# Performance work log

Hardware: AMD Instinct MI355X
Metric: run time of the kernel (lower is better)

## Reference

```python
"""Two-layer hybrid decoder trunk with parallel gated token mixers (Griffin-style merge).

Each layer computes:
  h = RMSNorm(x)
  one combined input projection of h, column-partitioned into
    A: short gated convolution (B, C, x_in)
    B: multi-scale retention, chunkwise-recurrent form (q, k, v, swish gate)
    C: chunked causal spatial-gating MLP (u, v)
    D: multi-head latent attention (compressed q, compressed kv, decoupled rotary key)
    per-branch, per-channel sigmoid merge gates (4 x D_MODEL)
  each branch output (width 512) -> its own D_MODEL-wide branch projection,
  merged = sum_i sigmoid(gate_i) * branch_i, x += merged @ W_out
  x += SwiGLU(RMSNorm(x))
then a final RMSNorm.

Inputs: x (BATCH, SEQ, D_MODEL) float32, positions (BATCH, SEQ) int32, per-layer weights
stacked on a leading DEPTH axis. Output: (BATCH, SEQ, D_MODEL).
All mixers are causal: position t only reads positions <= t.
"""
import jax
import jax.numpy as jnp
from jax import lax
import numpy as np

D_MODEL = 1024
BATCH = 16
SEQ = 2048
DEPTH = 2

N_BRANCH = 4
BRANCH_W = 512
EPS = 1e-6
ROPE_THETA = 10000.0
CHUNK = 128

CONV_DIM = 512
CONV_W = 3
RET_HEADS = 4
RET_DK = 64
RET_DV = 128
SG_DIM = 512
SG_GROUPS = 4
SG_GROUP_DIM = SG_DIM // SG_GROUPS
MLA_HEADS = 8
MLA_NOPE = 64
MLA_ROPE = 32
MLA_V = 64
MLA_Q_RANK = 384
MLA_KV_RANK = 256
Q_BLOCK = 128
D_FF = ((8 * D_MODEL // 3 + 255) // 256) * 256

SPLIT_SIZES = (CONV_DIM, CONV_DIM, CONV_DIM,
               RET_HEADS * RET_DK, RET_HEADS * RET_DK, RET_HEADS * RET_DV, RET_HEADS * RET_DV,
               SG_DIM, SG_DIM,
               MLA_Q_RANK, MLA_KV_RANK, MLA_ROPE,
               N_BRANCH * D_MODEL)
N_IN = int(sum(SPLIT_SIZES))
SPLIT_POINTS = tuple(int(v) for v in np.cumsum(SPLIT_SIZES)[:-1])


def rms_norm(x, g):
    xf = x.astype(jnp.float32)
    y = xf * lax.rsqrt(jnp.mean(xf * xf, axis=-1, keepdims=True) + EPS)
    return (y * g.astype(jnp.float32)).astype(x.dtype)


def ln_plain(x):
    xf = x.astype(jnp.float32)
    mu = jnp.mean(xf, axis=-1, keepdims=True)
    var = jnp.mean(jnp.square(xf - mu), axis=-1, keepdims=True)
    return (xf - mu) * lax.rsqrt(var + EPS)


def layer_norm(x, g, b):
    return (ln_plain(x) * g.astype(jnp.float32) + b.astype(jnp.float32)).astype(x.dtype)


def rope_tables(positions, dim):
    inv = ROPE_THETA ** (-jnp.arange(0, dim, 2, dtype=jnp.float32) / dim)
    ang = positions.astype(jnp.float32)[..., None] * inv
    return jnp.cos(ang), jnp.sin(ang)


def apply_rope(x, cos, sin):
    c = cos[:, :, None, :]
    s = sin[:, :, None, :]
    x1, x2 = jnp.split(x, 2, axis=-1)
    out = jnp.concatenate([x1 * c - x2 * s, x1 * s + x2 * c], axis=-1)
    return out.astype(x.dtype)


def causal_conv(x, w):
    seq = x.shape[1]
    xp = jnp.pad(x, ((0, 0), (CONV_W - 1, 0), (0, 0)))
    return sum(w[i] * xp[:, i:i + seq] for i in range(CONV_W))


def retention(q, k, v, cos, sin):
    bsz, seq = q.shape[0], q.shape[1]
    n_chunks = seq // CHUNK
    q = apply_rope(q, cos, sin)
    k = apply_rope(k, cos, sin) * (RET_DK ** -0.5)
    q = q.reshape(bsz, n_chunks, CHUNK, RET_HEADS, RET_DK)
    k = k.reshape(bsz, n_chunks, CHUNK, RET_HEADS, RET_DK)
    v = v.reshape(bsz, n_chunks, CHUNK, RET_HEADS, RET_DV)
    log_gamma = jnp.log1p(-jnp.exp2(-5.0 - jnp.arange(RET_HEADS, dtype=jnp.float32)))
    idx = jnp.arange(CHUNK, dtype=jnp.float32)
    diff = idx[:, None] - idx[None, :]
    decay = jnp.where(diff >= 0, jnp.exp(jnp.maximum(diff, 0.0)[None] * log_gamma[:, None, None]), 0.0)
    scores = jnp.einsum('bnihd,bnjhd->bnhij', q, k) * decay
    o_inner = jnp.einsum('bnhij,bnjhe->bnihe', scores, v)
    zeta = jnp.exp((CHUNK - 1 - idx)[:, None] * log_gamma[None, :])
    xi = jnp.exp((idx + 1.0)[:, None] * log_gamma[None, :])
    chunk_decay = jnp.exp(CHUNK * log_gamma)
    kv = jnp.einsum('bnjhd,bnjhe,jh->nbhde', k, v, zeta).astype(jnp.float32)

    def step(state, kv_n):
        return chunk_decay[None, :, None, None] * state + kv_n, state

    init = jnp.zeros((bsz, RET_HEADS, RET_DK, RET_DV), jnp.float32)
    _, prev_states = lax.scan(step, init, kv)
    o_cross = jnp.einsum('bnihd,nbhde,ih->bnihe', q, prev_states, xi)
    o = ln_plain(o_inner + o_cross).astype(v.dtype)
    return o.reshape(bsz, seq, RET_HEADS * RET_DV)


def spatial_gating(u, v, ln_g, ln_b, ws, bs):
    bsz, seq = u.shape[0], u.shape[1]
    n_chunks = seq // CHUNK
    v = layer_norm(v, ln_g, ln_b).reshape(bsz, n_chunks, CHUNK, SG_GROUPS, SG_GROUP_DIM)
    w = jnp.tril(ws)
    s = jnp.einsum('gij,bnjgd->bnigd', w, v) + bs.T[None, None, :, :, None]
    return u * s.reshape(bsz, seq, SG_DIM)


def mla(c_q, c_kv, k_pe, q_norm, w_uq, kv_norm, w_ukv, cos, sin):
    bsz, seq = c_q.shape[0], c_q.shape[1]
    q = (rms_norm(c_q, q_norm) @ w_uq).reshape(bsz, seq, MLA_HEADS, MLA_NOPE + MLA_ROPE)
    q_nope, q_pe = q[..., :MLA_NOPE], apply_rope(q[..., MLA_NOPE:], cos, sin)
    kv = (rms_norm(c_kv, kv_norm) @ w_ukv).reshape(bsz, seq, MLA_HEADS, MLA_NOPE + MLA_V)
    k_nope, v = kv[..., :MLA_NOPE], kv[..., MLA_NOPE:]
    k_pe = apply_rope(k_pe[:, :, None, :], cos, sin)[:, :, 0]
    scale = (MLA_NOPE + MLA_ROPE) ** -0.5
    outs = []
    for blk in range(seq // Q_BLOCK):
        q0 = blk * Q_BLOCK
        kend = q0 + Q_BLOCK
        s = (jnp.einsum('bqhd,bkhd->bhqk', q_nope[:, q0:kend], k_nope[:, :kend])
             + jnp.einsum('bqhd,bkd->bhqk', q_pe[:, q0:kend], k_pe[:, :kend]))
        s = s.astype(jnp.float32) * scale
        mask = jnp.arange(kend)[None, :] <= (q0 + jnp.arange(Q_BLOCK))[:, None]
        s = jnp.where(mask, s, jnp.float32(-1e30))
        p = jax.nn.softmax(s, axis=-1).astype(v.dtype)
        outs.append(jnp.einsum('bhqk,bkhd->bqhd', p, v[:, :kend]))
    o = jnp.concatenate(outs, axis=1)
    return o.reshape(bsz, seq, MLA_HEADS * MLA_V)


def hybrid_layer(x, cos_r, sin_r, cos_m, sin_m, norm_mix, w_in, b_gate, conv_w,
                 sg_ln_g, sg_ln_b, sg_ws, sg_b, mla_q_norm, mla_w_uq, mla_kv_norm, mla_w_ukv,
                 w_branch, w_out, norm_ffn, w_ffn_in, w_ffn_out):
    bsz, seq = x.shape[0], x.shape[1]
    h = rms_norm(x, norm_mix)
    proj = h @ w_in
    (a_b, a_c, a_x, r_q, r_k, r_v, r_g, s_u, s_v,
     m_cq, m_ckv, m_kpe, gate_logits) = jnp.split(proj, SPLIT_POINTS, axis=-1)
    y_a = a_b * causal_conv(a_c * a_x, conv_w)
    y_r = jax.nn.silu(r_g) * retention(
        r_q.reshape(bsz, seq, RET_HEADS, RET_DK), r_k.reshape(bsz, seq, RET_HEADS, RET_DK),
        r_v.reshape(bsz, seq, RET_HEADS, RET_DV), cos_r, sin_r)
    y_s = spatial_gating(jax.nn.gelu(s_u), jax.nn.gelu(s_v), sg_ln_g, sg_ln_b, sg_ws, sg_b)
    y_m = mla(m_cq, m_ckv, m_kpe, mla_q_norm, mla_w_uq, mla_kv_norm, mla_w_ukv, cos_m, sin_m)
    gates = jax.nn.sigmoid(gate_logits.reshape(bsz, seq, N_BRANCH, D_MODEL) + b_gate)
    merged = sum(gates[:, :, i] * (y @ w_branch[i]) for i, y in enumerate((y_a, y_r, y_s, y_m)))
    x = x + merged @ w_out
    g, u = jnp.split(rms_norm(x, norm_ffn) @ w_ffn_in, 2, axis=-1)
    return x + (jax.nn.silu(g) * u) @ w_ffn_out


def setup_inputs(seed: int = 0) -> dict:
    key = jax.random.key(seed)
    ks = jax.random.split(key, 24)
    f32 = jnp.float32

    def nrm(k, shape, scale):
        return jax.random.normal(k, shape, f32) * scale

    def gain(k, shape):
        return 1.0 + 0.02 * jax.random.normal(k, shape, f32)

    offsets = jax.random.randint(ks[1], (BATCH, 1), 0, 4096, dtype=jnp.int32)
    positions = offsets + jnp.arange(SEQ, dtype=jnp.int32)[None, :]
    return {
        'x': jax.random.normal(ks[0], (BATCH, SEQ, D_MODEL), f32),
        'positions': positions,
        'norm_mix': gain(ks[2], (DEPTH, D_MODEL)),
        'w_in': nrm(ks[3], (DEPTH, D_MODEL, N_IN), D_MODEL ** -0.5),
        'b_gate': nrm(ks[4], (DEPTH, N_BRANCH, D_MODEL), 0.02),
        'conv_w': nrm(ks[5], (DEPTH, CONV_W, CONV_DIM), CONV_W ** -0.5),
        'sg_ln_g': gain(ks[6], (DEPTH, SG_DIM)),
        'sg_ln_b': nrm(ks[7], (DEPTH, SG_DIM), 0.02),
        'sg_ws': nrm(ks[8], (DEPTH, SG_GROUPS, CHUNK, CHUNK), CHUNK ** -0.5),
        'sg_b': gain(ks[9], (DEPTH, SG_GROUPS, CHUNK)),
        'mla_q_norm': gain(ks[10], (DEPTH, MLA_Q_RANK)),
        'mla_w_uq': nrm(ks[11], (DEPTH, MLA_Q_RANK, MLA_HEADS * (MLA_NOPE + MLA_ROPE)), MLA_Q_RANK ** -0.5),
        'mla_kv_norm': gain(ks[12], (DEPTH, MLA_KV_RANK)),
        'mla_w_ukv': nrm(ks[13], (DEPTH, MLA_KV_RANK, MLA_HEADS * (MLA_NOPE + MLA_V)), MLA_KV_RANK ** -0.5),
        'w_branch': nrm(ks[14], (DEPTH, N_BRANCH, BRANCH_W, D_MODEL), BRANCH_W ** -0.5),
        'w_out': nrm(ks[15], (DEPTH, D_MODEL, D_MODEL), D_MODEL ** -0.5),
        'norm_ffn': gain(ks[16], (DEPTH, D_MODEL)),
        'w_ffn_in': nrm(ks[17], (DEPTH, D_MODEL, 2 * D_FF), D_MODEL ** -0.5),
        'w_ffn_out': nrm(ks[18], (DEPTH, D_FF, D_MODEL), D_FF ** -0.5),
        'final_norm': gain(ks[19], (D_MODEL,)),
    }


def reference(x, positions, norm_mix, w_in, b_gate, conv_w, sg_ln_g, sg_ln_b, sg_ws, sg_b,
              mla_q_norm, mla_w_uq, mla_kv_norm, mla_w_ukv, w_branch, w_out, norm_ffn,
              w_ffn_in, w_ffn_out, final_norm):
    cos_r, sin_r = rope_tables(positions, RET_DK)
    cos_m, sin_m = rope_tables(positions, MLA_ROPE)
    for l in range(DEPTH):
        x = hybrid_layer(x, cos_r, sin_r, cos_m, sin_m, norm_mix[l], w_in[l], b_gate[l], conv_w[l],
                         sg_ln_g[l], sg_ln_b[l], sg_ws[l], sg_b[l], mla_q_norm[l], mla_w_uq[l],
                         mla_kv_norm[l], mla_w_ukv[l], w_branch[l], w_out[l], norm_ffn[l],
                         w_ffn_in[l], w_ffn_out[l])
    return rms_norm(x, final_norm)
```

## Files before the change

kernel.hip:

```cpp
#include <hip/hip_runtime.h>
#include <hip/hip_cooperative_groups.h>
#include <cstdio>
#include <cstdint>
namespace cg = cooperative_groups;

#define LAS __attribute__((address_space(3)))
#define PG8_LAS __attribute__((address_space(3)))
typedef unsigned short bf16_t;
typedef short bf16x8 __attribute__((ext_vector_type(8)));
typedef float f32x4 __attribute__((ext_vector_type(4)));
typedef float f32x2 __attribute__((ext_vector_type(2)));
typedef unsigned u32x4 __attribute__((ext_vector_type(4)));
typedef unsigned u32x2 __attribute__((ext_vector_type(2)));

constexpr int DM = 1024, SEQ = 2048, NBATCH = 16, MTOT = NBATCH * SEQ, MH = MTOT / 2, NIN = 8864, DFF = 2816, NLAYER = 2;
constexpr int LDP = 3584;
constexpr int PC_AB = 0, PC_CX = 512, PC_RQ = 1024, PC_RK = 1280, PC_RV = 1536, PC_RG = 2048, PC_SU = 2560, PC_SV = 3072;
constexpr int NA_PHYS = 4864;
constexpr float EPS = 1e-6f;
constexpr float QSCALE = 0.10206207261596577f * 1.4426950408889634f;

__device__ __forceinline__ float bf2f(unsigned b) { return __uint_as_float(b << 16); }
__device__ __forceinline__ float bflo(unsigned w) { return __uint_as_float(w << 16); }
__device__ __forceinline__ float bfhi(unsigned w) { return __uint_as_float(w & 0xffff0000u); }
// ... 458 lines not shown
                }
                s = quad_reduce(s);
                if (fq == 0) ssq[(size_t)row * 16 + u.pn * 4 + wc] = s;
                asm volatile("" ::: "memory");
            }
    }
};

struct EpiFfnIn {
    static constexpr bool PERM = true, AFTER_DRAIN = false, SEG = false;
    static constexpr int TABLES = 1;
    const float* ssq; const LAS float* rsl; bf16_t* act;
    __device__ __forceinline__ void operator()(const f32x4 (&acc)[2][2][4][2], const Unit& u, int wr, int wc, int fr, int fq) const {
        const int lc0 = wc * 32 + 8 * fq;
        int rl0 = wr * 64 + fr; asm volatile("" : "+v"(rl0));
        const int rowbase = u.pm * BM + rl0; const LAS float* rsu = rsl + u.idx * 256 + rl0;
#pragma unroll
        for (int ai = 0; ai < 2; ++ai)
#pragma unroll
            for (int m = 0; m < 4; ++m) {
                const int row = rowbase + ai * HALF + m * 16;
                const float rs = rsu[ai * HALF + m * 16];
                bf16_t* dst = act + (size_t)row * DFF + 128 * u.pn + (lc0 >> 1);
#pragma unroll
                for (int bj = 0; bj < 2; ++bj) {
                    const f32x4 g = acc[ai][bj][m][0] * rs, uu = acc[ai][bj][m][1] * rs; const f32x4 o = silu4(g) * uu;
                    u32x2 w; w.x = cvt_pk_bf16(o[0], o[1]); w.y = cvt_pk_bf16(o[2], o[3]); *(u32x2*)(dst + bj * 64) = w;
                }
            }
    }
};

template <class Epi> __device__ __forceinline__ void run_gemm(LAS unsigned char* lds, const bf16_t* A, int lda, const bf16_t* Bt, int ldb, int K, int N, const Epi& E, int M = MH) {
    asm volatile("" : "+s"(lda), "+s"(ldb), "+s"(K), "+s"(N), "+s"(M));
    pg8::Gemm g{A, Bt, lda, ldb, K}; pg8::StaticOrder S; S.init(M, N, (int)gridDim.x, (int)blockIdx.x);
    if constexpr (Epi::TABLES >= 1) { fill_rs_table(lds, E.ssq, S); if constexpr (Epi::TABLES == 2) fill_gate_bias(lds, E.bgate, S); __syncthreads(); }
    pg8::gemm_phase<Epi, pg8::StaticOrder, true, true>(lds, g, S, E);
}

enum { MAP_NAT = 0, MAP_INA = 1, MAP_GATE = 2, MAP_UQ = 3, MAP_UKV = 4, MAP_FI = 5 };
__device__ __forceinline__ int pair8(int p, int half) { const int q = p >> 3, j = p & 7; return (j < 4) ? (4 * q + j) : (half + 4 * q + (j - 4)); }
__device__ __forceinline__ int map_col(int id, int n) {
    switch (id) {
    case MAP_INA:
        if (n < 512) return n;
        if (n < 1536) { const int c = n - 512, q = c >> 3, j = c & 7; return (j < 4) ? (512 + 4 * q + j) : (1024 + 4 * q + (j - 4)); }
        if (n < 2048) { const int c = n - 1536, base = (c >> 8) ? 1792 : 1536, cc = c & 255, h = cc >> 6; return base + 64 * h + pair8(cc & 63, 32); }
        if (n < 4096) return n;
        if (n < 4608) { const int c = n - 4096; if (c < 384) return 4096 + c; if (c < 416) return 4736 + pair8(c - 384, 16); return -1; }
        return 4480 + (n - 4608);
    case MAP_GATE: return 4768 + n;
    case MAP_UQ: { const int h = n / 96, c = n % 96; return (c < 64) ? (96 * h + c) : (96 * h + 64 + pair8(c - 64, 16)); }
    case MAP_UKV: { const int h = (n & 511) >> 6, d = n & 63; return 128 * h + d + ((n >= 512) ? 64 : 0); }
    case MAP_FI: { const int q = n >> 3, j = n & 7; return (j < 4) ? (4 * q + j) : (DFF + 4 * q + (j - 4)); }
    default: return n;
    }
}
__device__ __forceinline__ void transpose_item(const float* W, int K, int Nsrc, const float* ksc, bf16_t* WT, int mapid, int nblk, LAS float* scr, int item, int lane) {
    const int kb = item / nblk, nb = item % nblk, k0 = 64 * kb, n0 = 32 * nb;
    const int sc = map_col(mapid, n0 + (lane & 31));
    float tv[32];
#pragma unroll
    for (int i = 0; i < 32; ++i) { const int kk = 2 * i + (lane >> 5); tv[i] = (sc >= 0) ? W[(size_t)(k0 + kk) * Nsrc + sc] : 0.f; }
#pragma unroll
    for (int i = 0; i < 32; ++i) { const int kk = 2 * i + (lane >> 5); float v = tv[i]; if (ksc) v *= ksc[k0 + kk]; scr[kk * 33 + (lane & 31)] = v; }
    asm volatile("s_waitcnt lgkmcnt(0)" ::: "memory");
    const int c = lane & 7;
#pragma unroll
    for (int j = 0; j < 4; ++j) { const int n = (lane >> 3) + 8 * j; const LAS float* s = scr + (8 * c) * 33 + n;
        u32x4 o; o.x = cvt_pk_bf16(s[0 * 33], s[1 * 33]); o.y = cvt_pk_bf16(s[2 * 33], s[3 * 33]); o.z = cvt_pk_bf16(s[4 * 33], s[5 * 33]); o.w = cvt_pk_bf16(s[6 * 33], s[7 * 33]);
        *(u32x4*)(WT + (size_t)(n0 + n) * K + k0 + 8 * c) = o; }
    asm volatile("s_waitcnt lgkmcnt(0)" ::: "memory");
}

constexpr size_t WO_INA = 0, WO_GATE = WO_INA + (size_t)4864 * 1024, WO_UQ = WO_GATE + (size_t)4096 * 1024, WO_UKV = WO_UQ + (size_t)768 * 384, WO_BR = WO_UKV + (size_t)1024 * 256,
                 WO_OUT = WO_BR + (size_t)1024 * 2048, WO_FI = WO_OUT + (size_t)1024 * 1024, WO_FO = WO_FI + (size_t)5632 * 1024, WL_ELEMS = WO_FO + (size_t)1024 * 2816;
constexpr size_t OFF_W = 0, OFF_XB = OFF_W + 2 * WL_ELEMS * 2, OFF_SSQ = OFF_XB + (size_t)MTOT * 1024 * 2, OFF_TAB = OFF_SSQ + (size_t)MTOT * 16 * 4, OFF_PG = OFF_TAB + (size_t)MTOT * 96 * 4,
                 OFF_CQ = OFF_PG + (size_t)4 * MH * 1024 * 2, OFF_CKV = OFF_CQ + (size_t)MH * 512 * 2, OFF_SQQ = OFF_CKV + (size_t)MH * 256 * 2, OFF_SQKV = OFF_SQQ + (size_t)MH * 8 * 4,
                 OFF_Q = OFF_SQKV + (size_t)MH * 4 * 4, OFF_KV = OFF_Q + (size_t)MH * 768 * 2, OFF_Y = OFF_KV + (size_t)MH * 1024 * 2, OFF_RVT = OFF_Y + (size_t)MH * 2048 * 2, OFF_BAR = OFF_RVT + (size_t)MH * 512 * 2, OFF_RKT = OFF_BAR + 16384, OFF_KVT = OFF_RKT + (size_t)MH * 256 * 2, OFF_RQKG = OFF_KVT + (size_t)512 * 128 * 64 * 4, OFF_END = OFF_RQKG + (size_t)MH * 1024 * 2;
static_assert(OFF_XB % 256 == 0 && OFF_END <= (size_t)536870912 && OFF_PG + (size_t)MTOT * DFF * 2 <= OFF_KV, "workspace map");

struct Args { const float* in[20]; float* out; unsigned char* ws; };

constexpr int I_INA = 16 * 152, I_GATE = 16 * 128, I_UQ = 6 * 24, I_UKV = 4 * 32, I_BR = 32 * 32, I_OUT = 16 * 32, I_FI = 16 * 176, I_FO = 44 * 32;
constexpr int I_L = I_INA + I_GATE + I_UQ + I_UKV + I_BR + I_OUT + I_FI + I_FO;
__device__ __forceinline__ void convert_weight_item(const Args& a, int it, LAS float* scr, int lane) {
    bf16_t* Wb = (bf16_t*)(a.ws + OFF_W);
    const int l = it / I_L; int r = it % I_L; bf16_t* WL = Wb + (size_t)l * WL_ELEMS;
    const float* w_in = a.in[3] + (size_t)l * 1024 * NIN;
    if (r < I_INA) { transpose_item(w_in, 1024, NIN, a.in[2] + l * 1024, WL + WO_INA, MAP_INA, 152, scr, r, lane); return; } r -= I_INA;
    if (r < I_GATE) { transpose_item(w_in, 1024, NIN, a.in[2] + l * 1024, WL + WO_GATE, MAP_GATE, 128, scr, r, lane); return; } r -= I_GATE;
    if (r < I_UQ) { transpose_item(a.in[11] + (size_t)l * 384 * 768, 384, 768, a.in[10] + l * 384, WL + WO_UQ, MAP_UQ, 24, scr, r, lane); return; } r -= I_UQ;
    if (r < I_UKV) { transpose_item(a.in[13] + (size_t)l * 256 * 1024, 256, 1024, a.in[12] + l * 256, WL + WO_UKV, MAP_UKV, 32, scr, r, lane); return; } r -= I_UKV;
    if (r < I_BR) { transpose_item(a.in[14] + (size_t)l * 2048 * 1024, 2048, 1024, nullptr, WL + WO_BR, MAP_NAT, 32, scr, r, lane); return; } r -= I_BR;
    if (r < I_OUT) { transpose_item(a.in[15] + (size_t)l * 1024 * 1024, 1024, 1024, nullptr, WL + WO_OUT, MAP_NAT, 32, scr, r, lane); return; } r -= I_OUT;
    if (r < I_FI) { transpose_item(a.in[17] + (size_t)l * 1024 * 2 * DFF, 1024, 2 * DFF, a.in[16] + l * 1024, WL + WO_FI, MAP_FI, 176, scr, r, lane); return; } r -= I_FI;
    transpose_item(a.in[18] + (size_t)l * DFF * 1024, DFF, 1024, nullptr, WL + WO_FO, MAP_NAT, 32, scr, r, lane);
}
__device__ __forceinline__ bool defer_layer1_weights() { return gridDim.x == 256; }
__device__ __forceinline__ void tail_convert(const Args& a, LAS unsigned char* lds, int quarter) {
    if (!defer_layer1_weights() || blockIdx.x < 192) return;
    int tid_ = threadIdx.x; asm volatile("" : "+v"(tid_)); const int lane = tid_ & 63, wave = __builtin_amdgcn_readfirstlane(tid_ >> 6);
    LAS float* scr = (LAS float*)(lds + wave * 16384);
    const int w = ((int)blockIdx.x - 192) * 8 + wave, lo = I_L + quarter * (I_L / 4), hi = I_L + (quarter + 1) * (I_L / 4);
    for (int it = lo + w; it < hi; it += 64 * 8) convert_weight_item(a, it, scr, lane);
    __syncthreads();
}
__device__ __forceinline__ void p0_prep(const Args& a, LAS unsigned char* lds) {
    int tid_ = threadIdx.x; asm volatile("" : "+v"(tid_)); const int tid = tid_, lane = tid & 63, wave = __builtin_amdgcn_readfirstlane(tid >> 6);
    const int gw = blockIdx.x * 8 + wave, NGW = gridDim.x * 8;
    LAS float* scr = (LAS float*)(lds + wave * 16384);
    const int p0_items = defer_layer1_weights() ? I_L : 2 * I_L;
    for (int it = gw; it < p0_items; it += NGW) convert_weight_item(a, it, scr, lane);
    bf16_t* XB = (bf16_t*)(a.ws + OFF_XB); float* SSQ = (float*)(a.ws + OFF_SSQ);
    for (int m0 = gw * 4; m0 < MTOT; m0 += NGW * 4) {
        f32x4 v[4][4];
#pragma unroll
        for (int rr = 0; rr < 4; ++rr) { const f32x4* xr = (const f32x4*)(a.in[0] + (size_t)(m0 + rr) * 1024) + lane;
#pragma unroll
            for (int j = 0; j < 4; ++j) v[rr][j] = xr[64 * j]; }
#pragma unroll
        for (int rr = 0; rr < 4; ++rr) { const int m = m0 + rr; float s = 0.f;
#pragma unroll
            for (int j = 0; j < 4; ++j) s += hsq4(v[rr][j]);
            s = wave_sum(s);
            u32x2* o8 = (u32x2*)(XB + (size_t)m * 1024) + lane;
#pragma unroll
            for (int j = 0; j < 4; ++j) { u32x2 w; w.x = cvt_pk_bf16(v[rr][j][0], v[rr][j][1]); w.y = cvt_pk_bf16(v[rr][j][2], v[rr][j][3]); o8[64 * j] = w; }
            if (lane < 16) SSQ[(size_t)m * 16 + lane] = (lane == 0) ? s : 0.f; }
    }
    float* tmc = (float*)(a.ws + OFF_TAB); float* tms = tmc + (size_t)MTOT * 16; float* trc = tms + (size_t)MTOT * 16; float* trs = trc + (size_t)MTOT * 32;
    const int* pos = (const int*)a.in[1];
    for (int i = blockIdx.x * 512 + tid; i < MTOT * 48; i += gridDim.x * 512) {
        const int t = i / 48, j = i % 48; const bool mla = j < 16; const int f = mla ? j : (j - 16);
        const float inv = exp2f(-(float)(2 * f) / (mla ? 32.0f : 64.0f) * 13.287712379549449f);
        const float ang = (float)pos[t] * inv;
        const double rev = (double)ang * 0.15915494309189535; const float fr = (float)(rev - floor(rev));
        const float c = __builtin_amdgcn_cosf(fr), s = __builtin_amdgcn_sinf(fr);
        if (mla) { tmc[(size_t)t * 16 + f] = c; tms[(size_t)t * 16 + f] = s; } else { trc[(size_t)t * 32 + f] = c; trs[(size_t)t * 32 + f] = s; }
    }
}

__device__ __forceinline__ void conv_phase(const bf16_t* proj, const float* cw, bf16_t* Y) {
    int tid_ = threadIdx.x; asm volatile("" : "+v"(tid_));
    const int stride = gridDim.x * 512;
    for (int idx0 = blockIdx.x * 512 + tid_; idx0 < MH * 64; idx0 += 4 * stride) {
        u32x4 ab[4], x0[4], x1[4], x2[4]; const u32x4 z = (u32x4){0u, 0u, 0u, 0u};
#pragma unroll
        for (int u = 0; u < 4; ++u) { const int idx = idx0 + u * stride; if (idx < MH * 64) { const int row = idx >> 6, c = (idx & 63) * 8, t = row & (SEQ - 1); const bf16_t* p = proj + (size_t)row * LDP;
            ab[u] = *(const u32x4*)(p + PC_AB + c); x0[u] = *(const u32x4*)(p + PC_CX + c);
            x1[u] = t >= 1 ? *(const u32x4*)(p - LDP + PC_CX + c) : z; x2[u] = t >= 2 ? *(const u32x4*)(p - 2 * LDP + PC_CX + c) : z; } }
#pragma unroll
        for (int u = 0; u < 4; ++u) { const int idx = idx0 + u * stride; if (idx < MH * 64) { const int row = idx >> 6, c = (idx & 63) * 8;
            float a[8], e0[8], e1[8], e2[8]; unpack8(ab[u], a); unpack8(x0[u], e0); unpack8(x1[u], e1); unpack8(x2[u], e2);
            f32x4 o0, o1;
#pragma unroll
            for (int j = 0; j < 8; ++j) { const float v = a[j] * (cw[c + j] * e2[j] + cw[512 + c + j] * e1[j] + cw[1024 + c + j] * e0[j]); if (j < 4) o0[j] = v; else o1[j - 4] = v; }
            *(u32x4*)(Y + (size_t)row * 2048 + c) = pack8(o0, o1); } }
    }
}

__device__ __forceinline__ void sg_phase(LAS unsigned char* lds, const bf16_t* proj, const float* lng, const float* lnb, const float* ws, const float* bs, bf16_t* Y) {
    int tid_ = threadIdx.x; asm volatile("" : "+v"(tid_)); const int tid = tid_, lane = tid & 63, wid = __builtin_amdgcn_readfirstlane(tid >> 6);
    LAS bf16_t* V = (LAS bf16_t*)lds;
    for (int unit = blockIdx.x; unit < (MH / 128) * 4; unit += gridDim.x) {
        const int ch = unit >> 2, g = unit & 3, row0 = ch * 128;
        for (int r = 0; r < 16; ++r) {
            const int j = wid * 16 + r; float x[8]; unpack8(*(const u32x4*)(proj + (size_t)(row0 + j) * LDP + PC_SV + lane * 8), x);
            float s = 0.f;
#pragma unroll
            for (int k = 0; k < 8; ++k) s += x[k];
            const float mean = wave_sum(s) * (1.0f / 512.0f); float q = 0.f;
#pragma unroll
            for (int k = 0; k < 8; ++k) { x[k] -= mean; q += x[k] * x[k]; }
            const float rstd = __builtin_amdgcn_rsqf(wave_sum(q) * (1.0f / 512.0f) + EPS);
            if ((lane >> 4) == g) {
                f32x4 o0, o1;
#pragma unroll
                for (int k = 0; k < 8; ++k) { const float v = x[k] * rstd * lng[lane * 8 + k] + lnb[lane * 8 + k]; if (k < 4) o0[k] = v; else o1[k - 4] = v; }
                *(LAS u32x4*)(V + j * 128 + (lane & 15) * 8) = pack8(o0, o1);
            }
        }
        __syncthreads();
        const int d = tid & 127, iq = tid >> 7;
        for (int ii = 0; ii < 32; ++ii) {
            const int i = iq + 4 * ii; const float* wrow = ws + (size_t)(g * 128 + i) * 128; float s = 0.f;
            for (int j = 0; j <= i; ++j) s += wrow[j] * bf2f(V[j * 128 + d]);
            s += bs[g * 128 + i];
            const float uu = bf2f(proj[(size_t)(row0 + i) * LDP + PC_SU + g * 128 + d]);
            Y[(size_t)(row0 + i) * 2048 + 1024 + g * 128 + d] = (bf16_t)f2bf(uu * s);
        }
        __syncthreads();
    }
}

__device__ __forceinline__ void ret_naive(LAS unsigned char* lds, const bf16_t* proj, bf16_t* Y) {
// ... 578 lines not shown
        bf16x8 pf[2][2];
#pragma unroll
        for (int sub = 0; sub < 2; ++sub)
#pragma unroll
            for (int s2 = 0; s2 < 2; ++s2) { u32x4 w; w.x = cvt_pk_bf16(s[sub][8 * s2 + 0], s[sub][8 * s2 + 1]); w.y = cvt_pk_bf16(s[sub][8 * s2 + 2], s[sub][8 * s2 + 3]);
                w.z = cvt_pk_bf16(s[sub][8 * s2 + 4], s[sub][8 * s2 + 5]); w.w = cvt_pk_bf16(s[sub][8 * s2 + 6], s[sub][8 * s2 + 7]); pf[sub][s2] = __builtin_bit_cast(bf16x8, w); }
#pragma unroll
        for (int ep = 0; ep < NES; ep += 2) {
            bf16x8 vf[2][4];
#pragma unroll
            for (int e = 0; e < 2; ++e)
#pragma unroll
                for (int kk = 0; kk < 4; ++kk) vf[e][kk] = *(const LAS bf16x8*)(lds + KBYTES + (32 * (ep + e) + r) * VP + (4 * kh + kk) * 32 + hh * 16);
            __builtin_amdgcn_sched_barrier(0);
#pragma unroll
            for (int kk = 0; kk < 4; ++kk)
#pragma unroll
                for (int e = 0; e < 2; ++e) o[ep + e] = __builtin_amdgcn_mfma_f32_32x32x16_bf16(vf[e][kk], pf[kk >> 1][kk & 1], o[ep + e], 0, 0, 0);
        }
    }
    if (n > 0) {
        f32x16 oc[2];
#pragma unroll
        for (int e = 0; e < 2; ++e)
#pragma unroll
            for (int i = 0; i < 16; ++i) oc[e][i] = 0.f;
        bf16x8 sf[2][NKS];
#pragma unroll
        for (int e = 0; e < 2; ++e)
#pragma unroll
            for (int ks = 0; ks < NKS; ++ks) sf[e][ks] = *(const LAS bf16x8*)(lds + ST_OFF + (32 * (2 * kh + e) + r) * SP + ks * 32 + hh * 16);
#pragma unroll
        for (int ks = 0; ks < NKS; ++ks)
#pragma unroll
            for (int e = 0; e < 2; ++e) oc[e] = __builtin_amdgcn_mfma_f32_32x32x16_bf16(sf[e][ks], qf[ks], oc[e], 0, 0, 0);
        const float f = fast_exp2((float)((query & 127) + 1) * lg2);
        if (kh == 0) {
#pragma unroll
            for (int e = 0; e < 2; ++e)
#pragma unroll
                for (int i = 0; i < 16; ++i) o[e][i] += f * oc[e][i];
        } else {
#pragma unroll
            for (int e = 0; e < 2; ++e)
#pragma unroll
                for (int i = 0; i < 16; ++i) o[2 + e][i] += f * oc[e][i];
        }
    }
    __syncthreads();
    LAS float* X = (LAS float*)lds;
    if (kh == 1) {
#pragma unroll
        for (int e = 0; e < NES; ++e)
#pragma unroll
            for (int i = 0; i < 16; ++i) X[((wid & 3) * 64 + e * 16 + i) * 64 + lane] = o[e][i];
    }
    __syncthreads();
    if (kh == 0) {
#pragma unroll
        for (int e = 0; e < NES; ++e)
#pragma unroll
            for (int i = 0; i < 16; ++i) o[e][i] += X[((wid & 3) * 64 + e * 16 + i) * 64 + lane];
        float s1 = 0.f;
#pragma unroll
        for (int e = 0; e < NES; ++e)
#pragma unroll
            for (int i = 0; i < 16; ++i) s1 += o[e][i];
        const float mean = (s1 + __shfl_xor(s1, 32)) * (1.0f / 128.0f); float s2 = 0.f;
#pragma unroll
        for (int e = 0; e < NES; ++e)
#pragma unroll
            for (int i = 0; i < 16; ++i) { o[e][i] -= mean; s2 += o[e][i] * o[e][i]; }
        const float rstd = __builtin_amdgcn_rsqf((s2 + __shfl_xor(s2, 32)) * (1.0f / 128.0f) + EPS);
        const bf16_t* gp = proj + qrow * 1024 + 512 + hd * 128 + 4 * hh; bf16_t* yp = Y + qrow * 2048 + 512 + hd * 128 + 4 * hh;
#pragma unroll
        for (int e = 0; e < NES; ++e)
#pragma unroll
            for (int g = 0; g < 4; ++g) { const u32x2 gw = *(const u32x2*)(gp + 32 * e + 8 * g);
                u32x2 w; w.x = cvt_pk_bf16(o[e][4 * g] * rstd * bflo(gw.x), o[e][4 * g + 1] * rstd * bfhi(gw.x)); w.y = cvt_pk_bf16(o[e][4 * g + 2] * rstd * bflo(gw.y), o[e][4 * g + 3] * rstd * bfhi(gw.y)); *(u32x2*)(yp + 32 * e + 8 * g) = w; }
    }
    __syncthreads();
}
__device__ __forceinline__ void ret_chunk_phase(LAS unsigned char* lds, const bf16_t* proj, const bf16_t* RVT, const float* KVT, bf16_t* Y) {
    for (int pr = blockIdx.x; pr < 256; pr += gridDim.x) { const int bh = pr >> 3, p = pr & 7;
        ret_chunk_item(lds, bh >> 2, bh & 3, 15 - p, proj, RVT, KVT, Y);
        ret_chunk_item(lds, bh >> 2, bh & 3, p, proj, RVT, KVT, Y); }
}

__device__ __forceinline__ void final_norm(float* out, const float* ssq, const float* gfin) {
    int tid_ = threadIdx.x; asm volatile("" : "+v"(tid_));
    const int lane = tid_ & 63, wave = tid_ >> 6, nw = gridDim.x * 8;
    const f32x4* gr = (const f32x4*)gfin + lane; f32x4 gv[4];
#pragma unroll
    for (int j = 0; j < 4; ++j) gv[j] = gr[64 * j];
    for (int m0 = blockIdx.x * 8 + wave; m0 < MTOT; m0 += 2 * nw) {
        const int m1 = m0 + nw; const bool two = m1 < MTOT;
        f32x4* xa = (f32x4*)(out + (size_t)m0 * 1024) + lane; f32x4* xb2 = (f32x4*)(out + (size_t)(two ? m1 : m0) * 1024) + lane;
        f32x4 va[4], vb[4];
#pragma unroll
        for (int j = 0; j < 4; ++j) { va[j] = xa[64 * j]; vb[j] = xb2[64 * j]; }
        const float ra = rstd16(ssq + (size_t)m0 * 16, 1.0f / 1024.0f), rb = rstd16(ssq + (size_t)(two ? m1 : m0) * 16, 1.0f / 1024.0f);
#pragma unroll
        for (int j = 0; j < 4; ++j) xa[64 * j] = va[j] * ra * gv[j];
        if (two) {
#pragma unroll
            for (int j = 0; j < 4; ++j) xb2[64 * j] = vb[j] * rb * gv[j]; }
    }
}

#define XB_TMO      128
#define XB_XCNT(j)  (256  + 64 * (j))
#define XB_XSUB(j)  (1280 + 64 * (j))
#define XB_XGEN(j)  (2304 + 64 * (j))
#define XB_TOP      3328
#define XB_TOPGEN   3392
#define XCD_BAR_WORDS 3456
#define XB_SPIN_CAP (1u << 20)
__device__ __forceinline__ unsigned xb_ld(unsigned* p)              { return __hip_atomic_load(p, __ATOMIC_RELAXED, __HIP_MEMORY_SCOPE_AGENT); }
__device__ __forceinline__ unsigned xb_add(unsigned* p, unsigned v) { return __hip_atomic_fetch_add(p, v, __ATOMIC_RELAXED, __HIP_MEMORY_SCOPE_AGENT); }
__device__ __forceinline__ unsigned xb_xcc_id() { return (unsigned)__builtin_amdgcn_s_getreg((3 << 11) | 20) & 0xFu; }
#define XB_SPIN(cond, bar) do { unsigned _sp = 0; while (cond) { __builtin_amdgcn_s_sleep(1); \
    if ((++_sp & 255u) == 0u) { if (xb_ld(&(bar)[XB_TMO])) break; if (_sp > XB_SPIN_CAP) { atomicAdd(&(bar)[XB_TMO], 1u); break; } } } } while (0)
struct XcdBarrier { unsigned* bar; unsigned x; volatile LAS unsigned* st; };
__device__ __forceinline__ XcdBarrier xcd_barrier_post(unsigned* bar, volatile LAS unsigned* st) {
    XcdBarrier b; b.bar = bar; b.x = xb_xcc_id(); b.st = st;
    if (threadIdx.x == 0) (void)xb_add(&bar[XB_XCNT(b.x)], 1u);
    return b;
}
__device__ __forceinline__ void xcd_barrier_complete(unsigned* bar, unsigned x, unsigned& nloc, unsigned& nx) {
    const unsigned G = gridDim.x * gridDim.y * gridDim.z;
    unsigned sum, cnt, mine, sp = 0u;
    for (;;) {
        sum = 0u; cnt = 0u; mine = 0u;
#pragma unroll
        for (unsigned j = 0; j < 16; ++j) { const unsigned c = xb_ld(&bar[XB_XCNT(j)]); sum += c; cnt += (c > 0u) ? 1u : 0u; mine = (j == x) ? c : mine; }
        if (sum == G) break;
        __builtin_amdgcn_s_sleep(1);
        if ((++sp & 255u) == 0u) { if (xb_ld(&bar[XB_TMO])) break; if (sp > XB_SPIN_CAP) { atomicAdd(&bar[XB_TMO], 1u); break; } }
    }
    nloc = mine > 0u ? mine : 1u; nx = cnt > 0u ? cnt : 1u;
}
__device__ __forceinline__ void xcd_barrier(const XcdBarrier& b) {
    asm volatile("s_waitcnt vmcnt(0)" ::: "memory");
    __syncthreads();
    if (threadIdx.x == 0) {
        unsigned* bar = b.bar;
        __builtin_amdgcn_s_waitcnt(0);
        unsigned nloc = b.st[0], nx = b.st[1];
        if (nloc == 0u) { xcd_barrier_complete(bar, b.x, nloc, nx); b.st[0] = nloc; b.st[1] = nx; }
        const unsigned old = xb_add(&bar[XB_XSUB(b.x)], 1u);
        const unsigned gen = old / nloc;
        if (old + 1u == (gen + 1u) * nloc) {
            __builtin_amdgcn_fence(__ATOMIC_RELEASE, "agent");
            asm volatile("s_waitcnt vmcnt(0)" ::: "memory");
            const unsigned og = xb_add(&bar[XB_TOP], 1u);
            const unsigned tg = og / nx;
            if (og + 1u == (tg + 1u) * nx) xb_add(&bar[XB_TOPGEN], 1u);
            else XB_SPIN(xb_ld(&bar[XB_TOPGEN]) == tg, bar);
            __builtin_amdgcn_fence(__ATOMIC_ACQUIRE, "agent");
            xb_add(&bar[XB_XGEN(b.x)], 1u);
            asm volatile("s_waitcnt vmcnt(0)" ::: "memory");
        } else {
            XB_SPIN(xb_ld(&bar[XB_XGEN(b.x)]) == gen, bar);
            __builtin_amdgcn_fence(__ATOMIC_ACQUIRE, "agent");
            asm volatile("s_waitcnt vmcnt(0)" ::: "memory");
        }
    }
    __syncthreads();
}

constexpr int LDS_BYTES = 147456;
#ifdef PROBE_SYNC
#define GSYNC() do { xcd_barrier(xbar); xcd_barrier(xbar); } while (0)
#else
#define GSYNC() xcd_barrier(xbar)
#endif
__global__ void __launch_bounds__(512, 2) fwd_kernel(Args a) {
    extern __shared__ __attribute__((aligned(16))) unsigned char lds_raw[];
    LAS unsigned char* lds = (LAS unsigned char*)lds_raw;
    cg::grid_group grid = cg::this_grid();
    unsigned char* ws = a.ws;
    volatile LAS unsigned* xst = (volatile LAS unsigned*)(lds + XST_OFF);
    if (threadIdx.x < 4) xst[threadIdx.x] = 0u;
    if (blockIdx.x == 0) { unsigned* bw = (unsigned*)(ws + OFF_BAR); for (int i = threadIdx.x; i < XCD_BAR_WORDS; i += 512) bw[i] = 0u; }
    __syncthreads();

#ifndef SKIP_P0
    p0_prep(a, lds);
#ifdef PROBE_P0
    __syncthreads(); p0_prep(a, lds);
#endif
#endif

    grid.sync();
    const XcdBarrier xbar = xcd_barrier_post((unsigned*)(ws + OFF_BAR), xst);
    bf16_t* Wb = (bf16_t*)(ws + OFF_W);
    float* tmc0 = (float*)(ws + OFF_TAB); float* tms0 = tmc0 + (size_t)MTOT * 16; float* trc0 = tms0 + (size_t)MTOT * 16; float* trs0 = trc0 + (size_t)MTOT * 32;
    bf16_t* PROJ = (bf16_t*)(ws + OFF_PG); bf16_t* G = (bf16_t*)(ws + OFF_PG); bf16_t* ACT = (bf16_t*)(ws + OFF_PG);
    bf16_t* CQ = (bf16_t*)(ws + OFF_CQ); bf16_t* CKV = (bf16_t*)(ws + OFF_CKV); float* SQQ = (float*)(ws + OFF_SQQ); float* SQKV = (float*)(ws + OFF_SQKV);
    bf16_t* Qb = (bf16_t*)(ws + OFF_Q); bf16_t* KVb = (bf16_t*)(ws + OFF_KV); bf16_t* Y = (bf16_t*)(ws + OFF_Y); bf16_t* MERGED = (bf16_t*)(ws + OFF_KV); bf16_t* VTb = KVb + (size_t)MH * 512; bf16_t* RVT = (bf16_t*)(ws + OFF_RVT); bf16_t* RKT = (bf16_t*)(ws + OFF_RKT); float* KVT = (float*)(ws + OFF_KVT); bf16_t* RQKG = (bf16_t*)(ws + OFF_RQKG);
    for (int l = 0; l < NLAYER; ++l) {
        const bf16_t* WL = Wb + (size_t)l * WL_ELEMS;
        for (int half = 0; half < 2; ++half) {
            const size_t R0 = (size_t)half * MH;
            bf16_t* XB = (bf16_t*)(ws + OFF_XB) + R0 * 1024; float* SSQ = (float*)(ws + OFF_SSQ) + R0 * 16;
            const float* tmc = tmc0 + R0 * 16; const float* tms = tms0 + R0 * 16; const float* trc = trc0 + R0 * 32; const float* trs = trs0 + R0 * 32;
            float* XO = a.out + R0 * 1024;

#ifndef SKIP_INA
            { EpiInA E{SSQ, (const LAS float*)(lds + SPARE_OFF), PROJ, CQ, CKV, SQQ, SQKV, trc, trs, tmc, tms, RVT, RKT, RQKG}; run_gemm(lds, XB, 1024, WL + WO_INA, 1024, 1024, NA_PHYS, E); }
            if (l == 0) tail_convert(a, lds, 2 * half);
#ifdef PROBE_INA
            { EpiInA E{SSQ, (const LAS float*)(lds + SPARE_OFF), PROJ, CQ, CKV, SQQ, SQKV, trc, trs, tmc, tms, RVT, RKT, RQKG}; run_gemm(lds, XB, 1024, WL + WO_INA, 1024, 1024, NA_PHYS, E); }
#endif
#endif

            GSYNC();

#ifndef SKIP_UQ
            { EpiUpQ E{SQQ, tmc, tms, Qb}; run_gemm(lds, CQ, 512, WL + WO_UQ, 384, 384, 768, E); }
            if (l == 0) tail_convert(a, lds, 2 * half + 1);
#endif


#ifndef SKIP_UKV
            { EpiUpKV E{SQKV, KVb, VTb}; run_gemm(lds, CKV, 256, WL + WO_UKV, 256, 256, 1024, E); }
#endif


#ifndef SKIP_CONV
            conv_phase(PROJ, a.in[5] + (size_t)l * 3 * 512, Y);
#endif

            __syncthreads();

#ifndef SKIP_SG
            sg_phase2(lds, PROJ, a.in[6] + l * 512, a.in[7] + l * 512, a.in[8] + (size_t)l * 4 * 128 * 128, a.in[9] + l * 4 * 128, Y);
#ifdef PROBE_SG
            sg_phase2(lds, PROJ, a.in[6] + l * 512, a.in[7] + l * 512, a.in[8] + (size_t)l * 4 * 128 * 128, a.in[9] + l * 4 * 128, Y);
#endif
#endif


#ifndef SKIP_RET
            __syncthreads();
            kvt_phase(RVT, RKT, KVT);
#endif

            GSYNC();

#ifndef SKIP_RET
            ret_chunk_phase(lds, RQKG, RVT, KVT, Y);
#ifdef PROBE_RET
            ret_chunk_phase(lds, RQKG, RVT, KVT, Y);
#endif
#endif
#ifndef SKIP_ATT
            attn_phase(lds, Qb, KVb, CQ, VTb, Y);
#ifdef PROBE_ATT
            attn_phase(lds, Qb, KVb, CQ, VTb, Y);
#endif
#endif

            __syncthreads();

#ifndef SKIP_GATE
            { EpiGate E{SSQ, a.in[4] + (size_t)l * 4 * 1024, (const LAS float*)(lds + SPARE_OFF), (const LAS float*)(lds + BL_OFF), G}; run_gemm(lds, XB, 1024, WL + WO_GATE, 1024, 1024, 4096, E); }
#ifdef PROBE_GATE
            { EpiGate E{SSQ, a.in[4] + (size_t)l * 4 * 1024, (const LAS float*)(lds + SPARE_OFF), (const LAS float*)(lds + BL_OFF), G}; run_gemm(lds, XB, 1024, WL + WO_GATE, 1024, 1024, 4096, E); }
#endif
#endif

            GSYNC();

#ifndef SKIP_MERGED
            { EpiMerged E{G, MERGED}; run_gemm(lds, Y, 2048, WL + WO_BR, 2048, 2048, 1024, E); }
#ifdef PROBE_MERGED
            { EpiMerged E{G, MERGED}; run_gemm(lds, Y, 2048, WL + WO_BR, 2048, 2048, 1024, E); }
#endif
#endif

            GSYNC();

#ifndef SKIP_WOUT
            if (l == 0) { EpiRes<true, false> E{a.in[0] + R0 * 1024, nullptr, XB, SSQ}; run_gemm(lds, MERGED, 1024, WL + WO_OUT, 1024, 1024, 1024, E); }
            else { EpiRes<false, false> E{nullptr, nullptr, XB, SSQ}; run_gemm(lds, MERGED, 1024, WL + WO_OUT, 1024, 1024, 1024, E); }
#endif

            if (half == 1) GSYNC();
        }
        {
            bf16_t* XB = (bf16_t*)(ws + OFF_XB); float* SSQ = (float*)(ws + OFF_SSQ); float* XO = a.out;
#ifndef SKIP_FI
            { EpiFfnIn E{SSQ, (const LAS float*)(lds + SPARE_OFF), ACT}; run_gemm(lds, XB, 1024, WL + WO_FI, 1024, 1024, 2 * DFF, E, MTOT); }
#ifdef PROBE_FI
            { EpiFfnIn E{SSQ, (const LAS float*)(lds + SPARE_OFF), ACT}; run_gemm(lds, XB, 1024, WL + WO_FI, 1024, 1024, 2 * DFF, E, MTOT); }
#endif
#endif
            GSYNC();
#ifndef SKIP_FO
            if (l + 1 < NLAYER) { EpiRes<false, false> E{nullptr, nullptr, XB, SSQ}; run_gemm(lds, ACT, DFF, WL + WO_FO, DFF, DFF, 1024, E, MTOT); }
            else { EpiRes<false, true> E{nullptr, XO, XB, SSQ}; run_gemm(lds, ACT, DFF, WL + WO_FO, DFF, DFF, 1024, E, MTOT); }
#endif
            GSYNC();
// ... 25 lines not shown
```

Measured before the change: 3.920 ms.

## Convert all weights upfront and remap retention chunk work across XCDs

```diff
diff --git a/kernel.hip b/kernel.hip
--- a/kernel.hip
+++ b/kernel.hip
@@ -564,36 +564,25 @@
 
 struct Args { const float* in[20]; float* out; unsigned char* ws; };
 
-constexpr int I_INA = 16 * 152, I_GATE = 16 * 128, I_UQ = 6 * 24, I_UKV = 4 * 32, I_BR = 32 * 32, I_OUT = 16 * 32, I_FI = 16 * 176, I_FO = 44 * 32;
-constexpr int I_L = I_INA + I_GATE + I_UQ + I_UKV + I_BR + I_OUT + I_FI + I_FO;
-__device__ __forceinline__ void convert_weight_item(const Args& a, int it, LAS float* scr, int lane) {
-    bf16_t* Wb = (bf16_t*)(a.ws + OFF_W);
-    const int l = it / I_L; int r = it % I_L; bf16_t* WL = Wb + (size_t)l * WL_ELEMS;
-    const float* w_in = a.in[3] + (size_t)l * 1024 * NIN;
-    if (r < I_INA) { transpose_item(w_in, 1024, NIN, a.in[2] + l * 1024, WL + WO_INA, MAP_INA, 152, scr, r, lane); return; } r -= I_INA;
-    if (r < I_GATE) { transpose_item(w_in, 1024, NIN, a.in[2] + l * 1024, WL + WO_GATE, MAP_GATE, 128, scr, r, lane); return; } r -= I_GATE;
-    if (r < I_UQ) { transpose_item(a.in[11] + (size_t)l * 384 * 768, 384, 768, a.in[10] + l * 384, WL + WO_UQ, MAP_UQ, 24, scr, r, lane); return; } r -= I_UQ;
-    if (r < I_UKV) { transpose_item(a.in[13] + (size_t)l * 256 * 1024, 256, 1024, a.in[12] + l * 256, WL + WO_UKV, MAP_UKV, 32, scr, r, lane); return; } r -= I_UKV;
-    if (r < I_BR) { transpose_item(a.in[14] + (size_t)l * 2048 * 1024, 2048, 1024, nullptr, WL + WO_BR, MAP_NAT, 32, scr, r, lane); return; } r -= I_BR;
-    if (r < I_OUT) { transpose_item(a.in[15] + (size_t)l * 1024 * 1024, 1024, 1024, nullptr, WL + WO_OUT, MAP_NAT, 32, scr, r, lane); return; } r -= I_OUT;
-    if (r < I_FI) { transpose_item(a.in[17] + (size_t)l * 1024 * 2 * DFF, 1024, 2 * DFF, a.in[16] + l * 1024, WL + WO_FI, MAP_FI, 176, scr, r, lane); return; } r -= I_FI;
-    transpose_item(a.in[18] + (size_t)l * DFF * 1024, DFF, 1024, nullptr, WL + WO_FO, MAP_NAT, 32, scr, r, lane);
-}
-__device__ __forceinline__ bool defer_layer1_weights() { return gridDim.x == 256; }
-__device__ __forceinline__ void tail_convert(const Args& a, LAS unsigned char* lds, int quarter) {
-    if (!defer_layer1_weights() || blockIdx.x < 192) return;
-    int tid_ = threadIdx.x; asm volatile("" : "+v"(tid_)); const int lane = tid_ & 63, wave = __builtin_amdgcn_readfirstlane(tid_ >> 6);
-    LAS float* scr = (LAS float*)(lds + wave * 16384);
-    const int w = ((int)blockIdx.x - 192) * 8 + wave, lo = I_L + quarter * (I_L / 4), hi = I_L + (quarter + 1) * (I_L / 4);
-    for (int it = lo + w; it < hi; it += 64 * 8) convert_weight_item(a, it, scr, lane);
-    __syncthreads();
-}
 __device__ __forceinline__ void p0_prep(const Args& a, LAS unsigned char* lds) {
     int tid_ = threadIdx.x; asm volatile("" : "+v"(tid_)); const int tid = tid_, lane = tid & 63, wave = __builtin_amdgcn_readfirstlane(tid >> 6);
     const int gw = blockIdx.x * 8 + wave, NGW = gridDim.x * 8;
     LAS float* scr = (LAS float*)(lds + wave * 16384);
-    const int p0_items = defer_layer1_weights() ? I_L : 2 * I_L;
-    for (int it = gw; it < p0_items; it += NGW) convert_weight_item(a, it, scr, lane);
+    bf16_t* Wb = (bf16_t*)(a.ws + OFF_W);
+    constexpr int I_INA = 16 * 152, I_GATE = 16 * 128, I_UQ = 6 * 24, I_UKV = 4 * 32, I_BR = 32 * 32, I_OUT = 16 * 32, I_FI = 16 * 176, I_FO = 44 * 32;
+    constexpr int I_L = I_INA + I_GATE + I_UQ + I_UKV + I_BR + I_OUT + I_FI + I_FO;
+    for (int it = gw; it < 2 * I_L; it += NGW) {
+        const int l = it / I_L; int r = it % I_L; bf16_t* WL = Wb + (size_t)l * WL_ELEMS;
+        const float* w_in = a.in[3] + (size_t)l * 1024 * NIN;
+        if (r < I_INA) { transpose_item(w_in, 1024, NIN, a.in[2] + l * 1024, WL + WO_INA, MAP_INA, 152, scr, r, lane); continue; } r -= I_INA;
+        if (r < I_GATE) { transpose_item(w_in, 1024, NIN, a.in[2] + l * 1024, WL + WO_GATE, MAP_GATE, 128, scr, r, lane); continue; } r -= I_GATE;
+        if (r < I_UQ) { transpose_item(a.in[11] + (size_t)l * 384 * 768, 384, 768, a.in[10] + l * 384, WL + WO_UQ, MAP_UQ, 24, scr, r, lane); continue; } r -= I_UQ;
+        if (r < I_UKV) { transpose_item(a.in[13] + (size_t)l * 256 * 1024, 256, 1024, a.in[12] + l * 256, WL + WO_UKV, MAP_UKV, 32, scr, r, lane); continue; } r -= I_UKV;
+        if (r < I_BR) { transpose_item(a.in[14] + (size_t)l * 2048 * 1024, 2048, 1024, nullptr, WL + WO_BR, MAP_NAT, 32, scr, r, lane); continue; } r -= I_BR;
+        if (r < I_OUT) { transpose_item(a.in[15] + (size_t)l * 1024 * 1024, 1024, 1024, nullptr, WL + WO_OUT, MAP_NAT, 32, scr, r, lane); continue; } r -= I_OUT;
+        if (r < I_FI) { transpose_item(a.in[17] + (size_t)l * 1024 * 2 * DFF, 1024, 2 * DFF, a.in[16] + l * 1024, WL + WO_FI, MAP_FI, 176, scr, r, lane); continue; } r -= I_FI;
+        transpose_item(a.in[18] + (size_t)l * DFF * 1024, DFF, 1024, nullptr, WL + WO_FO, MAP_NAT, 32, scr, r, lane);
+    }
     bf16_t* XB = (bf16_t*)(a.ws + OFF_XB); float* SSQ = (float*)(a.ws + OFF_SSQ);
     for (int m0 = gw * 4; m0 < MTOT; m0 += NGW * 4) {
         f32x4 v[4][4];
@@ -1338,7 +1327,8 @@
     __syncthreads();
 }
 __device__ __forceinline__ void ret_chunk_phase(LAS unsigned char* lds, const bf16_t* proj, const bf16_t* RVT, const float* KVT, bf16_t* Y) {
-    for (int pr = blockIdx.x; pr < 256; pr += gridDim.x) { const int bh = pr >> 3, p = pr & 7;
+    const int vid0 = (gridDim.x % 8 == 0) ? (int)((blockIdx.x % 8) * (gridDim.x / 8) + blockIdx.x / 8) : (int)blockIdx.x;
+    for (int pr = vid0; pr < 256; pr += gridDim.x) { const int bh = pr >> 3, p = pr & 7;
         ret_chunk_item(lds, bh >> 2, bh & 3, 15 - p, proj, RVT, KVT, Y);
         ret_chunk_item(lds, bh >> 2, bh & 3, p, proj, RVT, KVT, Y); }
 }
@@ -1465,7 +1455,6 @@
 
 #ifndef SKIP_INA
             { EpiInA E{SSQ, (const LAS float*)(lds + SPARE_OFF), PROJ, CQ, CKV, SQQ, SQKV, trc, trs, tmc, tms, RVT, RKT, RQKG}; run_gemm(lds, XB, 1024, WL + WO_INA, 1024, 1024, NA_PHYS, E); }
-            if (l == 0) tail_convert(a, lds, 2 * half);
 #ifdef PROBE_INA
             { EpiInA E{SSQ, (const LAS float*)(lds + SPARE_OFF), PROJ, CQ, CKV, SQQ, SQKV, trc, trs, tmc, tms, RVT, RKT, RQKG}; run_gemm(lds, XB, 1024, WL + WO_INA, 1024, 1024, NA_PHYS, E); }
 #endif
@@ -1475,7 +1464,6 @@
 
 #ifndef SKIP_UQ
             { EpiUpQ E{SQQ, tmc, tms, Qb}; run_gemm(lds, CQ, 512, WL + WO_UQ, 384, 384, 768, E); }
-            if (l == 0) tail_convert(a, lds, 2 * half + 1);
 #endif
 
 
```

Measured after the change: 3.859 ms (median of 2 runs). About the same (-1.5%).
